# Performance work log

Hardware: AMD Instinct MI355X
Metric: run time of the kernel (lower is better)

## Reference

```python
"""Hybrid YOCO-style decoder trunk: DEPTH layers over all SEQ positions, all causal.

Layers 0..DEPTH//2-1 (mixer A): x += S5(rmsnorm(x)), a diagonal complex
state-space layer with a GELU/GLU output.
After the last A layer, one shared K/V (k1, k2, v with key RMS-norm) is computed
from rmsnorm(x).
Layers DEPTH//2..DEPTH-1 (mixer B): x += DiffAttn(rmsnorm(x)). Each B layer has
its own queries and attends to the shared K/V. Logits use QK-norm and a shared
T5 relative-position bias.
Every layer then applies x += ConvFFN(rmsnorm(x)), a gated MLP with a causal
depthwise width-3 conv, followed by
x += sigmoid(rmsnorm(x) W_gate[i]) * (p[i] W_proj[i]).

Inputs:  x (BATCH, SEQ, D_MODEL), p (DEPTH, BATCH, SEQ, PLE_DIM), weights.
Output:  (BATCH, SEQ, D_MODEL).
"""
import math
import jax, jax.numpy as jnp
from jax import lax

D_MODEL = 1024
BATCH = 16
SEQ = 2048
DEPTH = 4

N_A_LAYERS = DEPTH // 2
N_B_LAYERS = DEPTH - N_A_LAYERS
PLE_DIM = 256
SSM_DIM = D_MODEL
SSM_GROUP_DIM = 16
SSM_GROUPS = SSM_DIM // SSM_GROUP_DIM
SSM_STATE = 64
SSM_CHUNK = 128
N_HEADS = 8
HEAD_DIM = 64
Q_BLOCK = 128
REL_BUCKETS = 32
REL_MAX_EXACT = REL_BUCKETS // 2
REL_MAX_DIST = 128
D_FF = 2816
CONV_WIDTH = 3
NEG_INF = -1e30
EPS = 1e-6


def rms_norm(x, g):
    xf = x.astype(jnp.float32)
    y = xf * lax.rsqrt(jnp.mean(xf * xf, axis=-1, keepdims=True) + EPS)
    return (y * g.astype(jnp.float32)).astype(x.dtype)


def _ssm_combine(e_i, e_j):
    ar_i, ai_i, br_i, bi_i = e_i
    ar_j, ai_j, br_j, bi_j = e_j
    return (ar_j * ar_i - ai_j * ai_i,
            ar_j * ai_i + ai_j * ar_i,
            ar_j * br_i - ai_j * bi_i + br_j,
            ar_j * bi_i + ai_j * br_i + bi_j)


def s5_mixer(h, w_in, log_dt, lam_re, lam_im, b_re, b_im, c_re, c_im, d_skip, w_glu):
    f32 = jnp.float32
    bsz, seqlen, _ = h.shape
    u = h @ w_in
    dt = jnp.exp(log_dt.astype(f32))[:, None]
    lr = lam_re.astype(f32)
    li = lam_im.astype(f32)
    mag = jnp.exp(lr * dt)
    ab_r = mag * jnp.cos(li * dt)
    ab_i = mag * jnp.sin(li * dt)
    den = lr * lr + li * li
    f_r = ((ab_r - 1.0) * lr + ab_i * li) / den
    f_i = (ab_i * lr - (ab_r - 1.0) * li) / den
    br = b_re.astype(f32)
    bi = b_im.astype(f32)
    bb_r = f_r[..., None] * br - f_i[..., None] * bi
    bb_i = f_r[..., None] * bi + f_i[..., None] * br
    cr = c_re.astype(f32)
    ci = c_im.astype(f32)
    n_chunks = seqlen // SSM_CHUNK
    uc = u.astype(f32).reshape(bsz, n_chunks, SSM_CHUNK, SSM_GROUPS, SSM_GROUP_DIM)
    uc = uc.transpose(1, 2, 0, 3, 4)
    a_shape = (SSM_CHUNK, bsz, SSM_GROUPS, SSM_STATE)
    a_r = jnp.broadcast_to(ab_r, a_shape)
    a_i = jnp.broadcast_to(ab_i, a_shape)

    def chunk_step(carry, u_chunk):
        x_r0, x_i0 = carry
        bu_r = jnp.einsum("tbgc,gpc->tbgp", u_chunk, bb_r)
        bu_i = jnp.einsum("tbgc,gpc->tbgp", u_chunk, bb_i)
        pw_r, pw_i, s_r, s_i = lax.associative_scan(
            _ssm_combine, (a_r, a_i, bu_r, bu_i), axis=0)
        x_r = s_r + pw_r * x_r0 - pw_i * x_i0
        x_i = s_i + pw_r * x_i0 + pw_i * x_r0
        y = (jnp.einsum("tbgp,gcp->tbgc", x_r, cr)
             - jnp.einsum("tbgp,gcp->tbgc", x_i, ci))
        return (x_r[-1], x_i[-1]), y

    zeros = jnp.zeros((bsz, SSM_GROUPS, SSM_STATE), f32)
    _, ys = lax.scan(chunk_step, (zeros, zeros), uc)
    y = ys.transpose(2, 0, 1, 3, 4).reshape(bsz, seqlen, SSM_DIM)
    y = y + d_skip.astype(f32) * u.astype(f32)
    g = jax.nn.gelu(y).astype(h.dtype)
    val, gate = jnp.split(g @ w_glu, 2, axis=-1)
    return val * jax.nn.sigmoid(gate)


def t5_causal_bucket(rel):
    n = jnp.maximum(-rel, 0)
    nf = jnp.maximum(n, REL_MAX_EXACT).astype(jnp.float32)
    large = REL_MAX_EXACT + (jnp.log(nf / REL_MAX_EXACT)
                             / math.log(REL_MAX_DIST / REL_MAX_EXACT)
                             * (REL_BUCKETS - REL_MAX_EXACT)).astype(jnp.int32)
    large = jnp.minimum(large, REL_BUCKETS - 1)
    return jnp.where(n < REL_MAX_EXACT, n, large)


def shared_kv(x, kv_norm, kv_w, k_norm):
    bsz, seqlen, _ = x.shape
    kv = rms_norm(x, kv_norm) @ kv_w
    nk = 2 * N_HEADS * HEAD_DIM
    k = rms_norm(kv[..., :nk].reshape(bsz, seqlen, N_HEADS, 2, HEAD_DIM), k_norm)
    v = kv[..., nk:].reshape(bsz, seqlen, N_HEADS, 2 * HEAD_DIM)
    return k, v


def diff_attention(h, k, v, rel_bias, w_q, q_norm, lq1, lk1, lq2, lk2, subln, w_o, lam_init):
    f32 = jnp.float32
    bsz, seqlen, _ = h.shape
    q = rms_norm((h @ w_q).reshape(bsz, seqlen, N_HEADS, 2, HEAD_DIM), q_norm)
    lam = (jnp.exp(jnp.sum(lq1.astype(f32) * lk1.astype(f32)))
           - jnp.exp(jnp.sum(lq2.astype(f32) * lk2.astype(f32))) + lam_init)
    scale = HEAD_DIM ** -0.5
    n_blocks = seqlen // Q_BLOCK
    qb = q.reshape(bsz, n_blocks, Q_BLOCK, N_HEADS, 2, HEAD_DIM).transpose(1, 0, 2, 3, 4, 5)
    k_pos = jnp.arange(seqlen)

    def block(args):
        idx, qc = args
        q_pos = idx * Q_BLOCK + jnp.arange(Q_BLOCK)
        rel = k_pos[None, :] - q_pos[:, None]
        bias = rel_bias[t5_causal_bucket(rel)].astype(f32).transpose(2, 0, 1)
        s = jnp.einsum("bqhcd,bkhcd->bhcqk", qc, k).astype(f32) * scale
        s = s + bias[None, :, None]
        s = jnp.where(rel <= 0, s, NEG_INF)
        pm = jax.nn.softmax(s, axis=-1)
        attn = pm[:, :, 0] - lam * pm[:, :, 1]
        return jnp.einsum("bhqk,bkhe->bqhe", attn.astype(v.dtype), v)

    o = lax.map(block, (jnp.arange(n_blocks), qb))
    o = o.transpose(1, 0, 2, 3, 4).reshape(bsz, seqlen, N_HEADS, 2 * HEAD_DIM)
    o = rms_norm(o, subln) * (1.0 - lam_init)
    return o.reshape(bsz, seqlen, N_HEADS * 2 * HEAD_DIM) @ w_o


def conv_ffn(h, w_up, conv_w, conv_b, w_down):
    up = h @ w_up
    seqlen = up.shape[1]
    padded = jnp.pad(up, ((0, 0), (CONV_WIDTH - 1, 0), (0, 0)))
    c = conv_b
    for j in range(CONV_WIDTH):
        c = c + conv_w[j] * padded[:, j:j + seqlen]
    g, val = jnp.split(c, 2, axis=-1)
    return (jax.nn.gelu(g) * val) @ w_down


def setup_inputs(seed: int = 0) -> dict:
    key = jax.random.key(seed)
    ks = iter(jax.random.split(key, 40))
    f32 = jnp.float32

    def nrm(shape, scale):
        return jax.random.normal(next(ks), shape, f32) * scale

    def gain(shape):
        return 1.0 + nrm(shape, 0.05)

    na, nb = N_A_LAYERS, N_B_LAYERS
    lam_im = jnp.pi * jnp.arange(SSM_STATE, dtype=f32)
    return {
        "x": nrm((BATCH, SEQ, D_MODEL), 1.0),
        "p": nrm((DEPTH, BATCH, SEQ, PLE_DIM), 1.0),
        "ssm_norm": gain((na, D_MODEL)),
        "ssm_w_in": nrm((na, D_MODEL, SSM_DIM), D_MODEL ** -0.5),
        "ssm_log_dt": jax.random.uniform(next(ks), (na, SSM_GROUPS), f32,
                                         math.log(1e-3), math.log(1e-1)),
        "ssm_lambda_re": -0.5 + nrm((na, SSM_GROUPS, SSM_STATE), 0.01),
        "ssm_lambda_im": lam_im + nrm((na, SSM_GROUPS, SSM_STATE), 0.01),
        "ssm_b_re": nrm((na, SSM_GROUPS, SSM_STATE, SSM_GROUP_DIM), SSM_GROUP_DIM ** -0.5),
        "ssm_b_im": nrm((na, SSM_GROUPS, SSM_STATE, SSM_GROUP_DIM), SSM_GROUP_DIM ** -0.5),
        "ssm_c_re": nrm((na, SSM_GROUPS, SSM_GROUP_DIM, SSM_STATE), SSM_STATE ** -0.5),
        "ssm_c_im": nrm((na, SSM_GROUPS, SSM_GROUP_DIM, SSM_STATE), SSM_STATE ** -0.5),
        "ssm_d": nrm((na, SSM_DIM), 0.5),
        "ssm_w_glu": nrm((na, SSM_DIM, 2 * D_MODEL), SSM_DIM ** -0.5),
        "kv_norm": gain((D_MODEL,)),
        "kv_w": nrm((D_MODEL, 2 * N_HEADS * HEAD_DIM + N_HEADS * 2 * HEAD_DIM), D_MODEL ** -0.5),
        "k_norm": gain((HEAD_DIM,)),
        "attn_norm": gain((nb, D_MODEL)),
        "attn_w_q": nrm((nb, D_MODEL, 2 * N_HEADS * HEAD_DIM), D_MODEL ** -0.5),
        "q_norm": gain((nb, HEAD_DIM)),
        "lambda_q1": nrm((nb, HEAD_DIM), 0.1),
        "lambda_k1": nrm((nb, HEAD_DIM), 0.1),
        "lambda_q2": nrm((nb, HEAD_DIM), 0.1),
        "lambda_k2": nrm((nb, HEAD_DIM), 0.1),
        "subln": gain((nb, 2 * HEAD_DIM)),
        "attn_w_o": nrm((nb, N_HEADS * 2 * HEAD_DIM, D_MODEL), (N_HEADS * 2 * HEAD_DIM) ** -0.5),
        "rel_bias": nrm((REL_BUCKETS, N_HEADS), 0.5),
        "ffn_norm": gain((DEPTH, D_MODEL)),
        "ffn_w_up": nrm((DEPTH, D_MODEL, 2 * D_FF), D_MODEL ** -0.5),
        "ffn_conv_w": nrm((DEPTH, CONV_WIDTH, 2 * D_FF), CONV_WIDTH ** -0.5),
        "ffn_conv_b": nrm((DEPTH, 2 * D_FF), 0.02),
        "ffn_w_down": nrm((DEPTH, D_FF, D_MODEL), D_FF ** -0.5),
        "ple_norm": gain((DEPTH, D_MODEL)),
        "ple_w_gate": nrm((DEPTH, D_MODEL, D_MODEL), D_MODEL ** -0.5),
        "ple_w_proj": nrm((DEPTH, PLE_DIM, D_MODEL), PLE_DIM ** -0.5),
    }


def reference(x, p, ssm_norm, ssm_w_in, ssm_log_dt, ssm_lambda_re, ssm_lambda_im,
              ssm_b_re, ssm_b_im, ssm_c_re, ssm_c_im, ssm_d, ssm_w_glu,
              kv_norm, kv_w, k_norm, attn_norm, attn_w_q, q_norm,
              lambda_q1, lambda_k1, lambda_q2, lambda_k2, subln, attn_w_o, rel_bias,
              ffn_norm, ffn_w_up, ffn_conv_w, ffn_conv_b, ffn_w_down,
              ple_norm, ple_w_gate, ple_w_proj):
    k = v = None
    for i in range(DEPTH):
        if i < N_A_LAYERS:
            h = rms_norm(x, ssm_norm[i])
            x = x + s5_mixer(h, ssm_w_in[i], ssm_log_dt[i], ssm_lambda_re[i], ssm_lambda_im[i],
                             ssm_b_re[i], ssm_b_im[i], ssm_c_re[i], ssm_c_im[i],
                             ssm_d[i], ssm_w_glu[i])
        else:
            if i == N_A_LAYERS:
                k, v = shared_kv(x, kv_norm, kv_w, k_norm)
            j = i - N_A_LAYERS
            lam_init = 0.8 - 0.6 * math.exp(-0.3 * i)
            h = rms_norm(x, attn_norm[j])
            x = x + diff_attention(h, k, v, rel_bias, attn_w_q[j], q_norm[j],
                                   lambda_q1[j], lambda_k1[j], lambda_q2[j], lambda_k2[j],
                                   subln[j], attn_w_o[j], lam_init)
        h = rms_norm(x, ffn_norm[i])
        x = x + conv_ffn(h, ffn_w_up[i], ffn_conv_w[i], ffn_conv_b[i], ffn_w_down[i])
        gate = jax.nn.sigmoid(rms_norm(x, ple_norm[i]) @ ple_w_gate[i])
        x = x + gate * (p[i] @ ple_w_proj[i])
    return x
```

## Files before the change

### kernel.hip

```cpp
#include <hip/hip_runtime.h>
#include <hip/hip_cooperative_groups.h>
#include <stdint.h>
#include <stdio.h>
#include <string.h>
namespace cg = cooperative_groups;

typedef unsigned short bf16_t;
typedef short bf16x8 __attribute__((ext_vector_type(8)));
typedef float f32x4 __attribute__((ext_vector_type(4)));
typedef unsigned int u32x4 __attribute__((ext_vector_type(4)));
typedef unsigned int u32x2 __attribute__((ext_vector_type(2)));
typedef unsigned long long rss_t;
#define RSS_SCALE 16777216.f
#define LAS __attribute__((address_space(3)))

#ifndef REPMASK
#define REPMASK 0
#endif
#ifndef MK_SINGLE
#define MK_SINGLE 1
#endif

#define NTHR 512
#define LDS_BYTES 139264
// ... 469 lines not shown
        asm volatile("" ::: "memory");
        const int row = m0 + ROWL(m);
#pragma unroll
        for (int n = 0; n < 4; ++n) {
          const int tt = wc * 4 + n;
          const u32x2 uu = *(const u32x2*)(ugg + (size_t)row * 256 + tt * 16 + lq * 4);
          f32x4 y = acc[m][n];
          y[0] += dv[0] * bflo(uu.x); y[1] += dv[1] * bfhi(uu.x); y[2] += dv[2] * bflo(uu.y); y[3] += dv[3] * bfhi(uu.y);
          u32x2 o; o.x = pack2(gelu_t(y[0]), gelu_t(y[1])); o.y = pack2(gelu_t(y[2]), gelu_t(y[3]));
          *(u32x2*)(gyp + (size_t)(row * 16 + tt) * 1024 + g * 16 + lq * 4) = o;
        }
      }
    }
  }
}

__device__ __forceinline__ void ph_wglu(const bf16_t* gyp, const bf16_t* Wt, bf16_t* xbp, rss_t* rso, char* smem) {
  LANE_IDS
  RowPlain ar{gyp, 1024};
  for (int t = blockIdx.x; t < 128 * 8; t += gridDim.x) {
    int mt, nt; tile_map(t, 128, 8, mt, nt); const int m0 = mt * 256, n0 = nt * 256;
    f32x4 acc[8][4]; zero_acc(acc);
    kloop(acc, ar, Wt, 1024, m0, n0, 16, smem);
    EPI_IDS
    const int oc = ((n0 + wc * 64) >> 1) + lq * 8;
    u32x4 xq[2];
#pragma unroll
    for (int m = 0; m < 2; ++m) xq[m] = *(const u32x4*)(xbp + (size_t)(m0 + ROWL(m)) * 1024 + oc);
#pragma unroll
    for (int m = 0; m < 8; ++m) {
      const int row = m0 + ROWL(m);
      const size_t rowoff = (size_t)row * 1024;
      asm volatile("" ::: "memory");
      const u32x4 xr = xq[m & 1];
      f32x4 xa = (f32x4){bflo(xr.x), bfhi(xr.x), bflo(xr.y), bfhi(xr.y)}, xc = (f32x4){bflo(xr.z), bfhi(xr.z), bflo(xr.w), bfhi(xr.w)};
#pragma unroll
      for (int r = 0; r < 4; ++r) { xa[r] += acc[m][0][r] * sigm(acc[m][1][r]); xc[r] += acc[m][2][r] * sigm(acc[m][3][r]); }
      u32x4 o; o.x = pack2(xa[0], xa[1]); o.y = pack2(xa[2], xa[3]); o.z = pack2(xc[0], xc[1]); o.w = pack2(xc[2], xc[3]);
      *(u32x4*)(xbp + rowoff + oc) = o;
      float ss = sq4(xa) + sq4(xc);
      if (m + 2 < 8) xq[m & 1] = *(const u32x4*)(xbp + (size_t)(m0 + ROWL(m + 2)) * 1024 + oc);
      ss += __shfl_xor(ss, 16); ss += __shfl_xor(ss, 32);
      if (lq == 0) RSS_ADD(rso + row, ss);
    }
  }
}

__device__ __forceinline__ void ph_resid(const bf16_t* A, int K, const bf16_t* Bt, bf16_t* xbp, rss_t* rso, char* smem) {
  LANE_IDS
  RowPlain ar{A, K};
  for (int t = blockIdx.x; t < 128 * 4; t += gridDim.x) {
    int mt, nt; tile_map(t, 128, 4, mt, nt); const int m0 = mt * 256, n0 = nt * 256;
    f32x4 acc[8][4]; zero_acc(acc);
    kloop(acc, ar, Bt, K, m0, n0, K >> 6, smem);
    EPI_IDS
    u32x4 xq[2][2];
#pragma unroll
    for (int m = 0; m < 2; ++m)
#pragma unroll
      for (int p = 0; p < 2; ++p) xq[m][p] = *(const u32x4*)(xbp + (size_t)(m0 + ROWL(m)) * 1024 + n0 + COLP(p));
#pragma unroll
    for (int m = 0; m < 8; ++m) {
      const int row = m0 + ROWL(m);
      const size_t rowoff = (size_t)row * 1024;
      float ss = 0.f;
      asm volatile("" ::: "memory");
#pragma unroll
      for (int p = 0; p < 2; ++p) {
        const int oc = n0 + COLP(p);
        const u32x4 xr = xq[m & 1][p];
        f32x4 xa = acc[m][2 * p], xc = acc[m][2 * p + 1];
        xa[0] += bflo(xr.x); xa[1] += bfhi(xr.x); xa[2] += bflo(xr.y); xa[3] += bfhi(xr.y);
        xc[0] += bflo(xr.z); xc[1] += bfhi(xr.z); xc[2] += bflo(xr.w); xc[3] += bfhi(xr.w);
        u32x4 o; o.x = pack2(xa[0], xa[1]); o.y = pack2(xa[2], xa[3]); o.z = pack2(xc[0], xc[1]); o.w = pack2(xc[2], xc[3]);
        *(u32x4*)(xbp + rowoff + oc) = o;
        ss += sq4(xa) + sq4(xc);
      }
      if (m + 2 < 8) {
#pragma unroll
        for (int p = 0; p < 2; ++p) xq[m & 1][p] = *(const u32x4*)(xbp + (size_t)(m0 + ROWL(m + 2)) * 1024 + n0 + COLP(p));
      }
      ss += __shfl_xor(ss, 16); ss += __shfl_xor(ss, 32);
      if (lq == 0) RSS_ADD(rso + row, ss);
    }
  }
}

__device__ __forceinline__ void ph_halo_proj(const bf16_t* xbp, const rss_t* rs, const bf16_t* WupTp, float* halop, const bf16_t* pbf, const bf16_t* WpjTp, bf16_t* pj, char* smem) {
  LANE_IDS
  for (int t = blockIdx.x; t < 44; t += gridDim.x) {
    f32x4 acc[8][4]; zero_acc(acc);
    const int nt = t >> 1, kh = t & 1, m0 = 0, n0 = nt * 256;
    RowHalo ar{xbp, kh * 8};
    kloop(acc, ar, WupTp + kh * 512, 1024, m0, n0, 8, smem);
    EPI_IDS
#pragma unroll
    for (int m = 0; m < 8; ++m) {
      const int r = m0 + ROWL(m);
      int tok = 256 * (r >> 1) - 2 + (r & 1); tok = tok < 0 ? 0 : tok;
      const float rstd = RSTD(rs, tok);
#pragma unroll
      for (int n = 0; n < 4; ++n) *(f32x4*)(halop + (size_t)kh * 256 * 5632 + (size_t)r * 5632 + n0 + COLP(n >> 1) + (n & 1) * 4) = acc[m][n] * rstd;
    }
  }
}
__device__ __forceinline__ void ph_proj(const bf16_t* pbf, const bf16_t* WpjTp, bf16_t* pj, char* smem) {
  LANE_IDS
  for (int t = gridDim.x - 1 - blockIdx.x; t < 512; t += gridDim.x) {
    f32x4 acc[8][4]; zero_acc(acc);
    int mt, nt; tile_map(t, 128, 4, mt, nt); const int m0 = mt * 256, n0 = nt * 256;
    RowPlain ar{pbf, 256};
    kloop(acc, ar, WpjTp, 256, m0, n0, 4, smem);
    EPI_IDS
#pragma unroll
    for (int m = 0; m < 8; ++m) {
      const size_t rowoff = (size_t)(m0 + ROWL(m)) * 1024;
#pragma unroll
      for (int p = 0; p < 2; ++p) {
        const f32x4 a0 = acc[m][2 * p], a1 = acc[m][2 * p + 1];
        u32x4 o; o.x = pack2(a0[0], a0[1]); o.y = pack2(a0[2], a0[3]); o.z = pack2(a1[0], a1[1]); o.w = pack2(a1[2], a1[3]);
        *(u32x4*)(pj + rowoff + n0 + COLP(p)) = o;
      }
    }
  }
}

__device__ __forceinline__ void ph_up(const bf16_t* xbp, const rss_t* rs, const bf16_t* WupTp, const float* halop, const float* convw, const float* convb, bf16_t* actp, char* smem) {
  LANE_IDS
  RowPlain ar{xbp, 1024};
  bf16_t* st = (bf16_t*)(smem + 1024);
  for (int t = blockIdx.x; t < 128 * 22; t += gridDim.x) {
    int mt, nt; tile_map(t, 128, 22, mt, nt); const int m0 = mt * 256, n0 = nt * 256;
    f32x4 acc[8][4]; zero_acc(acc);
    kloop(acc, ar, WupTp, 1024, m0, n0, 16, smem);
    EPI_IDS
#pragma unroll
    for (int m = 0; m < 8; ++m) {
      const float rstd = RSTD(rs, m0 + ROWL(m));
#pragma unroll
      for (int p = 0; p < 2; ++p) {
        const f32x4 v0 = acc[m][2 * p] * rstd, v1 = acc[m][2 * p + 1] * rstd;
        u32x4 o; o.x = pack2(v0[0], v0[1]); o.y = pack2(v0[2], v0[3]); o.z = pack2(v1[0], v1[1]); o.w = pack2(v1[2], v1[3]);
        *(u32x4*)(st + (2 + ROWL(m)) * 256 + COLP(p)) = o;
      }
    }
    {
      const int j = tid >> 8, col = tid & 255;
      float hv = 0.f;
      if ((m0 & 2047) != 0) hv = halop[(size_t)(2 * mt + j) * 5632 + n0 + col] + halop[(size_t)256 * 5632 + (size_t)(2 * mt + j) * 5632 + n0 + col];
      st[j * 256 + col] = f2bf(hv);
    }
    __syncthreads();
    {
      const int cp = tid & 31, rg = tid >> 5;
      const int hc = nt * 128 + 4 * cp;
      float wg[3][4], wv[3][4], bg[4], bv[4];
#pragma unroll
      for (int j = 0; j < 3; ++j) {
        const f32x4 a = *(const f32x4*)(convw + j * 5632 + hc), c = *(const f32x4*)(convw + j * 5632 + 2816 + hc);
#pragma unroll
        for (int e = 0; e < 4; ++e) { wg[j][e] = a[e]; wv[j][e] = c[e]; }
      }
      {
        const f32x4 a = *(const f32x4*)(convb + hc), c = *(const f32x4*)(convb + 2816 + hc);
#pragma unroll
        for (int e = 0; e < 4; ++e) { bg[e] = a[e]; bv[e] = c[e]; }
      }
      const int r0 = rg * 16;
      u32x2 g2 = *(const u32x2*)(st + (r0) * 256 + 4 * cp), v2 = *(const u32x2*)(st + (r0) * 256 + 128 + 4 * cp);
      u32x2 g1 = *(const u32x2*)(st + (r0 + 1) * 256 + 4 * cp), v1 = *(const u32x2*)(st + (r0 + 1) * 256 + 128 + 4 * cp);
#pragma unroll 4
      for (int r = 0; r < 16; ++r) {
        const u32x2 g0 = *(const u32x2*)(st + (r0 + r + 2) * 256 + 4 * cp), v0 = *(const u32x2*)(st + (r0 + r + 2) * 256 + 128 + 4 * cp);
        float o4[4];
#pragma unroll
        for (int e = 0; e < 4; ++e) {
          const uint32_t wg2 = (e < 2) ? g2.x : g2.y, wg1 = (e < 2) ? g1.x : g1.y, wg0 = (e < 2) ? g0.x : g0.y;
          const uint32_t wv2 = (e < 2) ? v2.x : v2.y, wv1 = (e < 2) ? v1.x : v1.y, wv0 = (e < 2) ? v0.x : v0.y;
          const float a2 = (e & 1) ? bfhi(wg2) : bflo(wg2), a1 = (e & 1) ? bfhi(wg1) : bflo(wg1), a0 = (e & 1) ? bfhi(wg0) : bflo(wg0);
          const float c2 = (e & 1) ? bfhi(wv2) : bflo(wv2), c1 = (e & 1) ? bfhi(wv1) : bflo(wv1), c0 = (e & 1) ? bfhi(wv0) : bflo(wv0);
          const float cg = bg[e] + wg[0][e] * a2 + wg[1][e] * a1 + wg[2][e] * a0;
          const float cv = bv[e] + wv[0][e] * c2 + wv[1][e] * c1 + wv[2][e] * c0;
          o4[e] = gelu_t(cg) * cv;
        }
        u32x2 o; o.x = pack2(o4[0], o4[1]); o.y = pack2(o4[2], o4[3]);
        *(u32x2*)(actp + (size_t)(m0 + r0 + r) * 2816 + hc) = o;
        g2 = g1; g1 = g0; v2 = v1; v1 = v0;
      }
    }
  }
}

__device__ __forceinline__ void ph_ple(const bf16_t* xbp, const rss_t* rs, const bf16_t* WgtTp, float* xout, bf16_t* xnx, rss_t* rso, bool last, char* smem) {
  LANE_IDS
  RowPlain ar{xbp, 1024};
  for (int t = blockIdx.x; t < 128 * 4; t += gridDim.x) {
    int mt, nt; tile_map(t, 128, 4, mt, nt); const int m0 = mt * 256, n0 = nt * 256;
    f32x4 acc[8][4]; zero_acc(acc);
    kloop(acc, ar, WgtTp, 1024, m0, n0, 16, smem);
    EPI_IDS
    u32x4 xq[2][2], pq[2][2]; float rq[2];
#pragma unroll
    for (int m = 0; m < 2; ++m) {
      rq[m] = RSTD(rs, m0 + ROWL(m));
#pragma unroll
      for (int p = 0; p < 2; ++p) {
        xq[m][p] = *(const u32x4*)(xbp + (size_t)(m0 + ROWL(m)) * 1024 + n0 + COLP(p));
        pq[m][p] = *(const u32x4*)(xnx + (size_t)(m0 + ROWL(m)) * 1024 + n0 + COLP(p));
      }
    }
#pragma unroll
    for (int m = 0; m < 8; ++m) {
      const int row = m0 + ROWL(m);
      const size_t rowoff = (size_t)row * 1024;
      float ss = 0.f;
      asm volatile("" ::: "memory");
      const float rstd = rq[m & 1];
#pragma unroll
      for (int p = 0; p < 2; ++p) {
        const int oc = n0 + COLP(p);
        const u32x4 xr = xq[m & 1][p];
        const u32x4 pp = pq[m & 1][p];
        const f32x4 g0 = acc[m][2 * p], g1 = acc[m][2 * p + 1];
        f32x4 xa, xc;
        xa[0] = bflo(xr.x) + sigm(g0[0] * rstd) * bflo(pp.x);
        xa[1] = bfhi(xr.x) + sigm(g0[1] * rstd) * bfhi(pp.x);
        xa[2] = bflo(xr.y) + sigm(g0[2] * rstd) * bflo(pp.y);
        xa[3] = bfhi(xr.y) + sigm(g0[3] * rstd) * bfhi(pp.y);
        xc[0] = bflo(xr.z) + sigm(g1[0] * rstd) * bflo(pp.z);
        xc[1] = bfhi(xr.z) + sigm(g1[1] * rstd) * bfhi(pp.z);
        xc[2] = bflo(xr.w) + sigm(g1[2] * rstd) * bflo(pp.w);
        xc[3] = bfhi(xr.w) + sigm(g1[3] * rstd) * bfhi(pp.w);
        if (last) { *(f32x4*)(xout + rowoff + oc) = xa; *(f32x4*)(xout + rowoff + oc + 4) = xc; }
        else {
          u32x4 o; o.x = pack2(xa[0], xa[1]); o.y = pack2(xa[2], xa[3]); o.z = pack2(xc[0], xc[1]); o.w = pack2(xc[2], xc[3]);
          *(u32x4*)(xnx + rowoff + oc) = o;
          ss += sq4(xa) + sq4(xc);
        }
      }
      if (m + 2 < 8) {
        rq[m & 1] = RSTD(rs, m0 + ROWL(m + 2));
#pragma unroll
        for (int p = 0; p < 2; ++p) {
          xq[m & 1][p] = *(const u32x4*)(xbp + (size_t)(m0 + ROWL(m + 2)) * 1024 + n0 + COLP(p));
          pq[m & 1][p] = *(const u32x4*)(xnx + (size_t)(m0 + ROWL(m + 2)) * 1024 + n0 + COLP(p));
        }
      }
      if (!last) {
        ss += __shfl_xor(ss, 16); ss += __shfl_xor(ss, 32);
        if (lq == 0) RSS_ADD(rso + row, ss);
      }
    }
  }
}

__device__ __forceinline__ void ph_kvq(const bf16_t* xbp, const rss_t* rs, const bf16_t* Wt, int NT, int coloff, const float* knorm, const float* qnorm,
                       bf16_t* Kbp, bf16_t* Vtp, bf16_t* Qbp, char* smem) {
  LANE_IDS
  RowPlain ar{xbp, 1024};
  const float qscale = 0.125f * 1.4426950408889634f;
  for (int t = blockIdx.x; t < 128 * NT; t += gridDim.x) {
    int mt, nt; tile_map(t, 128, NT, mt, nt); const int m0 = mt * 256, n0 = nt * 256;
    f32x4 acc[8][4]; zero_acc(acc);
    kloop(acc, ar, Wt, 1024, m0, n0, 16, smem);
    EPI_IDS
    const int cw = coloff + n0 + wc * 64;
#pragma unroll
    for (int m = 0; m < 8; ++m) {
      const int tok = m0 + ROWL(m);
      const float rstd = RSTD(rs, tok);
      f32x4 v[4];
      float ss = 0.f;
#pragma unroll
      for (int n = 0; n < 4; ++n) { v[n] = acc[m][n] * rstd; ss += sq4(v[n]); }
      if (cw >= 1024 && cw < 2048) {
        const int b = tok >> 11, tt = tok & 2047;
#pragma unroll
        for (int n = 0; n < 4; ++n)
#pragma unroll
          for (int r = 0; r < 4; ++r) {
            const int j = cw - 1024 + (n >> 1) * 32 + lq * 8 + (n & 1) * 4 + r;
            Vtp[((size_t)(b * 1024 + j)) * 2048 + tt] = f2bf(v[n][r]);
          }
      } else {
        ss += __shfl_xor(ss, 16); ss += __shfl_xor(ss, 32);
        const bool isq = cw >= 2048;
        const float hn = rsqrtf(ss * (1.f / 64.f) + EPSF) * (isq ? qscale : 1.f);
        const float* gn = isq ? qnorm : knorm;
        bf16_t* dst = isq ? (Qbp + (size_t)tok * 1024 + (cw - 2048)) : (Kbp + (size_t)tok * 1024 + cw);
#pragma unroll
        for (int p = 0; p < 2; ++p) {
          const int d0 = p * 32 + lq * 8;
          const f32x4 g0 = *(const f32x4*)(gn + d0), g1 = *(const f32x4*)(gn + d0 + 4);
          const f32x4 a0 = v[2 * p] * hn * g0, a1 = v[2 * p + 1] * hn * g1;
          u32x4 o; o.x = pack2(a0[0], a0[1]); o.y = pack2(a0[2], a0[3]); o.z = pack2(a1[0], a1[1]); o.w = pack2(a1[2], a1[3]);
          *(u32x4*)(dst + d0) = o;
        }
      }
    }
  }
}

#define ATT_COMPUTE(KT_, KST_) do { \
_Pragma("unroll") \
      for (int hf = 0; hf < 2; ++hf) { \
        const int key0 = (KT_) * 64 + hf * 32; \
        if (key0 > q0 + widu * 16 + 15) break;     \
        const char* Ks = KST_ + hf * 32 * 272; \
        const char* Vs = KST_ + 17408 + hf * 64; \
        const bool far = (q0 + widu * 16 - (key0 + 31)) >= 128;       \
        const bool diag = key0 + 31 > q0 + widu * 16;                \
        const float bfar = tab[128]; \
        float bias[2][4]; \
        if (!far) { \
_Pragma("unroll") \
          for (int nf = 0; nf < 2; ++nf) \
_Pragma("unroll") \
            for (int r = 0; r < 4; ++r) { \
              const int dist = qpos - (key0 + lq * 8 + nf * 4 + r); \
              const int idx = dist < 0 ? 0 : (dist > 128 ? 128 : dist); \
              bias[nf][r] = (diag && dist < 0) ? -1e30f : tab[idx]; \
            } \
        } else { \
_Pragma("unroll") \
          for (int nf = 0; nf < 2; ++nf) \
_Pragma("unroll") \
            for (int r = 0; r < 4; ++r) bias[nf][r] = 0.f; \
        } \
        bf16x8 pk[2]; \
_Pragma("unroll") \
        for (int c = 0; c < 2; ++c) { \
            \
          f32x4 sacc[2]; \
_Pragma("unroll") \
          for (int nf = 0; nf < 2; ++nf) { \
            f32x4 a;     \
            if (far) { const float kc = bfar - mb[c]; a = (f32x4){kc, kc, kc, kc}; } \
            else a = (f32x4){bias[nf][0] - mb[c], bias[nf][1] - mb[c], bias[nf][2] - mb[c], bias[nf][3] - mb[c]}; \
_Pragma("unroll") \
            for (int ks = 0; ks < 2; ++ks) { \
              const bf16x8 kf = *(const bf16x8*)(Ks + (8 * (lr >> 2) + 4 * nf + (lr & 3)) * 272 + (c * 64 + ks * 32 + lq * 8) * 2);     \
              a = __builtin_amdgcn_mfma_f32_16x16x32_bf16(kf, qf[c][ks], a, 0, 0, 0); \
            } \
            sacc[nf] = a; \
          } \
_Pragma("unroll") \
          for (int nf = 0; nf < 2; ++nf) \
_Pragma("unroll") \
            for (int r = 0; r < 4; ++r) sacc[nf][r] = __builtin_amdgcn_exp2f(sacc[nf][r]);     \
          union { uint32_t u[4]; bf16x8 v; } cvt; \
          cvt.u[0] = pack2(sacc[0][0], sacc[0][1]); cvt.u[1] = pack2(sacc[0][2], sacc[0][3]); \
          cvt.u[2] = pack2(sacc[1][0], sacc[1][1]); cvt.u[3] = pack2(sacc[1][2], sacc[1][3]); \
          pk[c] = cvt.v; \
        } \
          \
_Pragma("unroll") \
        for (int ef = 0; ef < 8; ++ef) { \
          const bf16x8 vfv = *(const bf16x8*)(Vs + (ef * 16 + lr) * 144 + lq * 16); \
          oacc[0][ef] = __builtin_amdgcn_mfma_f32_16x16x32_bf16(vfv, pk[0], oacc[0][ef], 0, 0, 0); \
          oacc[1][ef] = __builtin_amdgcn_mfma_f32_16x16x32_bf16(vfv, pk[1], oacc[1][ef], 0, 0, 0); \
        } \
          \
        oaccl[0] = __builtin_amdgcn_mfma_f32_16x16x32_bf16(onesf, pk[0], oaccl[0], 0, 0, 0); \
        oaccl[1] = __builtin_amdgcn_mfma_f32_16x16x32_bf16(onesf, pk[1], oaccl[1], 0, 0, 0); \
      } \
      } while (0)
__device__ __forceinline__ void ph_attn(const bf16_t* Qin, bf16_t* Oout, const bf16_t* Kbp, const bf16_t* Vtp, const float* tabgp, const float* knorm, const float* lq1, const float* lk1,
                        const float* lq2, const float* lk2, const float* subln, int Lidx, char* smc) {
  LANE_IDS
  const int lq = lane >> 4, lr = lane & 15;
  const int widu = __builtin_amdgcn_readfirstlane(wid);
  bf16x8 onesf;
#pragma unroll
  for (int e = 0; e < 8; ++e) onesf[e] = (short)0x3F80;
  float* tab = (float*)smc;
  char* stg = smc + 1024;
  float s1 = 0.f, s2 = 0.f, kmax = 0.f;
  for (int d = 0; d < 64; ++d) { s1 += lq1[d] * lk1[d]; s2 += lq2[d] * lk2[d]; kmax = fmaxf(kmax, fabsf(knorm[d])); }
  asm volatile("" : "+s"(Lidx));
  const float lam_init = (Lidx == 2) ? 0.47071302f : 0.55605820f;
  const float lam = expf(s1) - expf(s2) + lam_init;
  const float osc = 1.f - lam_init;
  const float kb = 8.08f * kmax;
  for (int w = blockIdx.x; w < 2048; w += gridDim.x) {
    const int i8 = w & 255, k8 = w >> 8, xcd = i8 & 7, slot = i8 >> 3, jq = slot & 15;
    const int bh = xcd + 8 * (2 * k8 + (slot >> 4));
    const int qb = (k8 & 1) ? (15 - jq) : jq;
    const int b = bh >> 3, h = bh & 7;
    const int q0 = qb * 128, tb = b * 2048;
    const int qpos = q0 + wid * 16 + lr;
    const bf16_t* kbase = Kbp + (size_t)tb * 1024 + h * 128;
    const bf16_t* vbase = Vtp + (size_t)(b * 8 + h) * 128 * 2048;
    const int nkt = 2 * (qb + 1);
    u32x4 kr0[2], vr0[2], kr1[2], vr1[2];
    if (tid < 130) tab[tid] = tabgp[h * 132 + tid];
    bf16x8 qf[2][2];
    float mb[2];
#pragma unroll
    for (int c = 0; c < 2; ++c) {
      float ss = 0.f;
#pragma unroll
      for (int ks = 0; ks < 2; ++ks) {
        const u32x4 qq = *(const u32x4*)(Qin + (size_t)(tb + qpos) * 1024 + h * 128 + c * 64 + ks * 32 + lq * 8);
        union { u32x4 u; bf16x8 v; } cv; cv.u = qq; qf[c][ks] = cv.v;
        ss += bflo(qq.x) * bflo(qq.x) + bfhi(qq.x) * bfhi(qq.x) + bflo(qq.y) * bflo(qq.y) + bfhi(qq.y) * bfhi(qq.y)
            + bflo(qq.z) * bflo(qq.z) + bfhi(qq.z) * bfhi(qq.z) + bflo(qq.w) * bflo(qq.w) + bfhi(qq.w) * bfhi(qq.w);
      }
      ss += __shfl_xor(ss, 16); ss += __shfl_xor(ss, 32);
      mb[c] = sqrtf(ss) * kb;
    }
#define ATT_LOAD(KR, VR, ST) do { _Pragma("unroll") for (int i = 0; i < 2; ++i) { const int v = tid + 512 * i; \
      KR[i] = *(const u32x4*)(kbase + (size_t)((ST) * 64 + (v >> 4)) * 1024 + (v & 15) * 8); \
      VR[i] = *(const u32x4*)(vbase + (size_t)(v >> 3) * 2048 + (ST) * 64 + (v & 7) * 8); } } while (0)
#define ATT_WRITE(KR, VR, BUF) do { char* Kn_ = stg + (BUF) * 35840; _Pragma("unroll") for (int i = 0; i < 2; ++i) { const int v = tid + 512 * i; \
      *(u32x4*)(Kn_ + (v >> 4) * 272 + (v & 15) * 16) = KR[i]; \
      *(u32x4*)(Kn_ + 17408 + (v >> 3) * 144 + (v & 7) * 16) = VR[i]; } } while (0)
    ATT_LOAD(kr0, vr0, 0);
    ATT_LOAD(kr1, vr1, 1);
    ATT_WRITE(kr0, vr0, 0);
    if (nkt > 2) ATT_LOAD(kr0, vr0, 2);
    __syncthreads();
    const float bmax = tab[129];
    mb[0] += bmax; mb[1] += bmax;
    f32x4 oacc[2][8];
#pragma unroll
    for (int c = 0; c < 2; ++c)
#pragma unroll
      for (int e = 0; e < 8; ++e) oacc[c][e] = (f32x4){0.f, 0.f, 0.f, 0.f};
    f32x4 oaccl[2] = {(f32x4){0.f, 0.f, 0.f, 0.f}, (f32x4){0.f, 0.f, 0.f, 0.f}};
    for (int kt = 0; kt < nkt; kt += 2) {
      ATT_COMPUTE(kt, stg);
      ATT_WRITE(kr1, vr1, 1);
      if (kt + 3 < nkt) ATT_LOAD(kr1, vr1, kt + 3);
      __syncthreads();
      ATT_COMPUTE(kt + 1, (stg + 35840));
      if (kt + 2 < nkt) ATT_WRITE(kr0, vr0, 0);
      if (kt + 4 < nkt) ATT_LOAD(kr0, vr0, kt + 4);
      __syncthreads();
    }
#undef ATT_LOAD
#undef ATT_WRITE
    const float l0 = oaccl[0][0], l1 = oaccl[1][0];
    const float i0 = 1.f / l0, i1 = lam / l1;
    float ss = 0.f;
#pragma unroll
    for (int e = 0; e < 8; ++e) {
      oacc[0][e] = oacc[0][e] * i0 - oacc[1][e] * i1;
      ss += sq4(oacc[0][e]);
    }
    ss += __shfl_xor(ss, 16); ss += __shfl_xor(ss, 32);
    const float rn = rsqrtf(ss * (1.f / 128.f) + EPSF) * osc;
#pragma unroll
    for (int e = 0; e < 8; ++e) {
      const f32x4 gv = *(const f32x4*)(subln + e * 16 + lq * 4);
      const f32x4 o = oacc[0][e] * rn * gv;
      u32x2 wv; wv.x = pack2(o[0], o[1]); wv.y = pack2(o[2], o[3]);
      *(u32x2*)(Oout + (size_t)(tb + qpos) * 1024 + h * 128 + e * 16 + lq * 4) = wv;
    }
  }
}

#define XB_TMO      128
#define XB_XCNT(j)  (256  + 64 * (j))
#define XB_XSUB(j)  (1280 + 64 * (j))
#define XB_XGEN(j)  (2304 + 64 * (j))
#define XB_TOP      3328
#define XB_TOPGEN   3392
#define XCD_BAR_WORDS 3456
#define XB_SPIN_CAP (1u << 18)

__device__ __forceinline__ unsigned xb_ld(unsigned* p)              { return __hip_atomic_load(p, __ATOMIC_RELAXED, __HIP_MEMORY_SCOPE_AGENT); }
__device__ __forceinline__ unsigned xb_add(unsigned* p, unsigned v) { return __hip_atomic_fetch_add(p, v, __ATOMIC_RELAXED, __HIP_MEMORY_SCOPE_AGENT); }
__device__ __forceinline__ unsigned xb_xcc_id() { return (unsigned)__builtin_amdgcn_s_getreg((3 << 11) | 20) & 0xFu; }
#define XB_SPIN(cond, bar) do { unsigned _sp = 0; while (cond) { __builtin_amdgcn_s_sleep(1); \
    if ((++_sp & 255u) == 0u) { if (xb_ld(&(bar)[XB_TMO])) break; if (_sp > XB_SPIN_CAP) { atomicAdd(&(bar)[XB_TMO], 1u); break; } } } } while (0)

struct XcdBarrier {
    unsigned* bar; unsigned x;
    volatile LAS unsigned* st;
};

__device__ __forceinline__ XcdBarrier xcd_barrier_post(unsigned* bar, volatile LAS unsigned* st) {
    XcdBarrier b; b.bar = bar; b.x = xb_xcc_id(); b.st = st;
    if (threadIdx.x == 0) (void)xb_add(&bar[XB_XCNT(b.x)], 1u);
    return b;
}
__device__ __forceinline__ void xcd_barrier_complete(unsigned* bar, unsigned x, unsigned& nloc, unsigned& nx) {
    const unsigned G = gridDim.x * gridDim.y * gridDim.z;
    unsigned sum, cnt, mine, sp = 0u;
    for (;;) {
        sum = 0u; cnt = 0u; mine = 0u;
#pragma unroll
        for (unsigned j = 0; j < 16; ++j) { const unsigned c = xb_ld(&bar[XB_XCNT(j)]); sum += c; cnt += (c > 0u) ? 1u : 0u; mine = (j == x) ? c : mine; }
        if (sum == G) break;
        __builtin_amdgcn_s_sleep(1);
        if ((++sp & 255u) == 0u) { if (xb_ld(&bar[XB_TMO])) break; if (sp > XB_SPIN_CAP) { atomicAdd(&bar[XB_TMO], 1u); break; } }
    }
    nloc = mine > 0u ? mine : 1u; nx = cnt > 0u ? cnt : 1u;
}

__device__ __forceinline__ void xcd_barrier(const XcdBarrier& b) {
    asm volatile("s_waitcnt vmcnt(0)" ::: "memory");
    __syncthreads();
    if (threadIdx.x == 0) {
        unsigned* bar = b.bar;
        __builtin_amdgcn_s_waitcnt(0);
        unsigned nloc = b.st[0], nx = b.st[1];
        if (nloc == 0u) { xcd_barrier_complete(bar, b.x, nloc, nx); b.st[0] = nloc; b.st[1] = nx; }
        const unsigned old = xb_add(&bar[XB_XSUB(b.x)], 1u);
        const unsigned gen = old / nloc;
        if (old + 1u == (gen + 1u) * nloc) {
            __builtin_amdgcn_fence(__ATOMIC_RELEASE, "agent");
            asm volatile("s_waitcnt vmcnt(0)" ::: "memory");
            const unsigned og = xb_add(&bar[XB_TOP], 1u);
            const unsigned tg = og / nx;
            if (og + 1u == (tg + 1u) * nx) xb_add(&bar[XB_TOPGEN], 1u);
            else XB_SPIN(xb_ld(&bar[XB_TOPGEN]) == tg, bar);
            __builtin_amdgcn_fence(__ATOMIC_ACQUIRE, "agent");
            xb_add(&bar[XB_XGEN(b.x)], 1u);
            asm volatile("s_waitcnt vmcnt(0)" ::: "memory");
        } else {
            XB_SPIN(xb_ld(&bar[XB_XGEN(b.x)]) == gen, bar);
            __builtin_amdgcn_fence(__ATOMIC_ACQUIRE, "agent");
            asm volatile("s_waitcnt vmcnt(0)" ::: "memory");
        }
    }
    __syncthreads();
}

#define PHASE_PTRS int z = 0; asm volatile("" : "+s"(z)); char* ws = P.ws + z; const float* const* in = P.in + z; float* x = P.out + z; (void)ws; (void)in; (void)x;
#define WinT ((bf16_t*)(ws + OFF_WIN))
#define WgluT ((bf16_t*)(ws + OFF_WGLU))
#define PT ((bf16_t*)(ws + OFF_PT))
#define YT ((bf16_t*)(ws + OFF_YT))
#define WkvqT ((bf16_t*)(ws + OFF_WKVQ))
#define WoT ((bf16_t*)(ws + OFF_WO))
#define WupT ((bf16_t*)(ws + OFF_WUP))
#define WdnT ((bf16_t*)(ws + OFF_WDN))
#define WgtT ((bf16_t*)(ws + OFF_WGT))
#define WpjT ((bf16_t*)(ws + OFF_WPJ))
#define a16 ((float*)(ws + OFF_SMALL))
#define tabg ((float*)(ws + OFF_SMALL + 65536))
#define SSMC ((float*)(ws + OFF_SMALL + 3584 * 1024))
#define OFF_BAR (OFF_SMALL + 3840 * 1024)
#define ROWSS(v) ((rss_t*)(ws + OFF_SMALL + 131072) + (size_t)(v) * 32768)
#define PBF ((bf16_t*)(ws + OFF_PBF))
#define XBCUR ((bf16_t*)(ws + ((L & 1) ? OFF_XB1 : OFF_XB0)))
#define XBNXT ((bf16_t*)(ws + ((L & 1) ? OFF_XB0 : OFF_XB1)))
#define ug ((bf16_t*)(ws + OFF_UG))
#define S_ ((float*)(ws + OFF_S))
#define Xc ((bf16_t*)(ws + OFF_XC))
#define gy ((bf16_t*)(ws + OFF_GY))
#define Kb ((bf16_t*)(ws + OFF_K))
#define Vt ((bf16_t*)(ws + OFF_VT))
#define QO ((bf16_t*)(ws + OFF_QO))
#define act ((bf16_t*)(ws + OFF_ACT))
#define halo ((float*)(ws + OFF_HALO))
__global__ void __launch_bounds__(NTHR, 2) yoco_mega(Params P) {
  extern __shared__ __attribute__((aligned(1024))) char smraw[];
  float* smf = (float*)smraw;
  volatile LAS unsigned* bst = (volatile LAS unsigned*)(LAS char*)(smraw + 139200);
  if (threadIdx.x == 0) { bst[0] = 0u; bst[1] = 0u; }
  __syncthreads();
  XcdBarrier gbar; gbar.bar = (unsigned*)(P.ws + OFF_BAR); gbar.x = 0; gbar.st = bst;
  if (P.coop) gbar = xcd_barrier_post((unsigned*)(P.ws + OFF_BAR), bst);
  if (P.ph_lo == 0 && blockIdx.x < 64) {
    PHASE_PTRS
    int tid_ = threadIdx.x; asm volatile("" : "+v"(tid_));
    if (tid_ < 128) ssm_consts(in[4], in[5], in[6], SSMC, a16, tid_ >> 6, blockIdx.x, tid_ & 63);
    __threadfence();
  }
  for (int ph = P.ph_lo; ph < P.ph_hi; ++ph) {
    const int L = ph / 10, s = ph % 10;
    const bool isA = L < 2;
    const int j = L - 2;
    const int nrep = ((REPMASK >> s) & 1) ? 2 : 1;
    for (int rep = 0; rep < nrep; ++rep) {
    if ((s == 0 && L == 0) || (s == 9 && L < 3)) {
      PHASE_PTRS
      const int LP = (s == 0) ? 0 : L + 1;
      const bool pA = LP < 2; const int jp = LP - 2;
      if (s == 9) ph_ple(XBCUR, ROWSS(3 * L + 2), WgtT, x, XBNXT, ROWSS(3 * L + 3), false, smraw);
      if (LP == 0) prep_x(in[0], (bf16_t*)(ws + OFF_XB0), ROWSS(0));
      prep_p(in[1] + (size_t)LP * 32768 * 256, PBF);
      if (pA) prep_ssm(SSMC + (size_t)LP * 16384, in[7] + (size_t)LP * 65536, in[8] + (size_t)LP * 65536,
                       in[9] + (size_t)LP * 65536, in[10] + (size_t)LP * 65536, PT, YT, smf);
      else if (jp == 0) prep_bias(in[25], tabg);
#pragma unroll 1
      for (int mi = 0; mi < 7; ++mi) {
        const float* src = nullptr; const float* gain = nullptr; bf16_t* dst = nullptr; int K = 1024, N = 1024, Nsub = 1024, mode = 0;
        if (mi == 0) { src = in[27] + (size_t)LP * 1024 * 5632; N = 5632; Nsub = 5632; dst = WupT; gain = in[26] + LP * 1024; mode = 2; }
        else if (mi == 1) { src = in[30] + (size_t)LP * 2816 * 1024; K = 2816; dst = WdnT; mode = 3; }
        else if (mi == 2) { if (LP != 0) continue; src = in[32]; dst = WgtT; gain = in[31]; mode = 3; }
        else if (mi == 3) { src = in[33] + (size_t)LP * 256 * 1024; K = 256; dst = WpjT; mode = 3; }
        else if (pA) {
          if (mi == 4) { src = in[3] + (size_t)LP * 1024 * 1024; dst = WinT; gain = in[2] + LP * 1024; mode = 3; }
          else if (mi == 5) { src = in[12] + (size_t)LP * 1024 * 2048; N = 2048; Nsub = 2048; dst = WgluT; mode = 1; }
          else continue;
        } else {
          if (mi == 4) { src = in[24] + (size_t)jp * 1024 * 1024; dst = WoT; mode = 3; }
          else if (mi == 5) { src = in[17] + (size_t)jp * 1024 * 1024; dst = WkvqT + (jp == 0 ? (size_t)2048 * 1024 : 0); gain = in[16] + jp * 1024; mode = 3; }
          else if (jp == 0) { src = in[14]; N = 2048; Nsub = 2048; dst = WkvqT; gain = in[13]; mode = 3; }
          else continue;
        }
        prep_mat(src, K, N, Nsub, dst, gain, mode, smf);
      }
    } else if (s == 1) {
      PHASE_PTRS
      if (isA) ph_win(XBCUR, ROWSS(3 * L), WinT, ug, smraw);
      else ph_kvq(XBCUR, ROWSS(3 * L), WkvqT, j == 0 ? 12 : 4, j == 0 ? 0 : 2048, in[15], in[18] + j * 64, Kb, Vt, QO, smraw);
      if (L >= 1) prep_mat(in[32] + (size_t)L * 1024 * 1024, 1024, 1024, 1024, WgtT, in[31] + L * 1024, 3, smf);
    } else if (s == 2) {
      PHASE_PTRS
      if (isA) ph_ssm_fused(ug, PT, YT, a16 + (size_t)L * 8192, Xc, in[11] + L * 1024, gy, smraw);
      else ph_attn(QO, (rep + 1 < nrep) ? (bf16_t*)(ws + 400 * MIB) : QO, Kb, Vt, tabg, in[15], in[19] + j * 64, in[20] + j * 64, in[21] + j * 64, in[22] + j * 64, in[23] + j * 128,
                   L, smraw);
    } else if (s == 3) {
      PHASE_PTRS
      ;
    } else if (s == 4) {
      PHASE_PTRS
      ;
    } else if (s == 5) {
      PHASE_PTRS
      if (isA) ph_wglu(gy, WgluT, XBCUR, ROWSS(3 * L + 1), smraw);
    } else if (s == 6) {
      PHASE_PTRS
      ph_halo_proj(XBCUR, ROWSS(3 * L + 1), WupT, halo, PBF, WpjT, XBNXT, smraw);
      ph_proj(PBF, WpjT, XBNXT, smraw);
    } else if (s == 7) {
      PHASE_PTRS
      ph_up(XBCUR, ROWSS(3 * L + 1), WupT, halo, in[28] + (size_t)L * 3 * 5632, in[29] + (size_t)L * 5632, act, smraw);
    } else if (s == 9) {
      PHASE_PTRS
      ph_ple(XBCUR, ROWSS(3 * L + 2), WgtT, x, XBNXT, ROWSS(3 * L + 3), true, smraw);
    }
    if (nrep > 1 && rep == 0 && P.coop) xcd_barrier(gbar);
    }
    if ((s == 3 && !isA) || s == 8) {
      PHASE_PTRS
      const bool dn = s == 8;
      ph_resid(dn ? act : QO, dn ? 2816 : 1024, dn ? WdnT : WoT, XBCUR, ROWSS(3 * L + (dn ? 2 : 1)), smraw);
    }
    if (P.coop && ph + 1 < P.ph_hi && !(!isA && (s == 4 || s == 5)) && !(isA && (s == 3 || s == 4)) && !(s == 0 && L > 0)) {
      if (P.coop == 2) cg::this_grid().sync();
      xcd_barrier(gbar);
      if (REPMASK & 1024) xcd_barrier(gbar);
    }
  }
}

extern "C" void kernel_launch(void* const* d_in, const int* in_sizes, int n_in, void* d_out, int out_size, void* d_ws, size_t ws_size,
                              hipStream_t stream) {
  static int grid_blocks = 0;
  if (!grid_blocks) {
    int dev = 0, cus = 0, per_cu = 0;
    (void)hipGetDevice(&dev);
    (void)hipDeviceGetAttribute(&cus, hipDeviceAttributeMultiprocessorCount, dev);
    if (hipFuncSetAttribute((const void*)yoco_mega, hipFuncAttributeMaxDynamicSharedMemorySize, LDS_BYTES) != hipSuccess)
      fprintf(stderr, "hipFuncSetAttribute(MaxDynamicSharedMemorySize) failed\n");
    (void)hipOccupancyMaxActiveBlocksPerMultiprocessor(&per_cu, (const void*)yoco_mega, NTHR, LDS_BYTES);
    if (per_cu < 1) { fprintf(stderr, "occupancy query says %d blocks/CU\n", per_cu); per_cu = 1; }
    if (per_cu > 1) per_cu = 1;
    grid_blocks = cus * per_cu;
    if (ws_size < WS_NEED) fprintf(stderr, "workspace too small: %zu < %llu\n", ws_size, (unsigned long long)WS_NEED);
  }
  Params P;
  memset(&P, 0, sizeof(P));
  for (int i = 0; i < 34; ++i) P.in[i] = (const float*)d_in[i];
  P.out = (float*)d_out;
  P.ws = (char*)d_ws;
#if MK_SINGLE
  P.ph_lo = 0; P.ph_hi = 40; P.coop = 1;
  (void)hipMemsetAsync((char*)d_ws + OFF_BAR, 0, XCD_BAR_WORDS * 4, stream);
  void* args[] = {&P};
  hipError_t e = hipLaunchCooperativeKernel((void*)yoco_mega, dim3(grid_blocks), dim3(NTHR), args, LDS_BYTES, stream);
  if (e != hipSuccess) fprintf(stderr, "cooperative launch failed: %s (grid %d)\n", hipGetErrorString(e), grid_blocks);
#else
  for (int ph = 0; ph < 40; ++ph) {
    const int L = ph / 10, s = ph % 10;
    if (L >= 2 && (s == 4 || s == 5)) continue;
    P.ph_lo = ph; P.ph_hi = ph + 1; P.coop = 0;
    hipLaunchKernelGGL(yoco_mega, dim3(grid_blocks), dim3(NTHR), LDS_BYTES, stream, P);
  }
#endif
}
```

Before: 5.561 ms.

## Reschedule attention inner loop with staged LDS loads and scalar row sums

Restructures the attention tile compute so K and V fragment loads from LDS are split into stages. These loads are interleaved with the QK and PV MFMAs, with sched_barriers fixing the order, and the half-tile loop is kept rolled. The softmax denominator is now accumulated in fp32 registers and reduced with lane shuffles at the end, replacing the extra ones-vector MFMA per half-tile. The relative bias is added after the MFMA instead of seeding the accumulator. This trades compiler scheduling freedom and some VALU adds for fewer MFMAs and better load/compute overlap, and it slightly changes the rounding of the row sums.

```diff
diff --git a/kernel.hip b/kernel.hip
--- a/kernel.hip
+++ b/kernel.hip
@@ -795,15 +795,14 @@
 }
 
 #define ATT_COMPUTE(KT_, KST_) do { \
-_Pragma("unroll") \
+_Pragma("unroll 1") \
       for (int hf = 0; hf < 2; ++hf) { \
         const int key0 = (KT_) * 64 + hf * 32; \
-        if (key0 > q0 + widu * 16 + 15) break;     \
+        if (key0 > q0 + wid * 16 + 15) break;     \
         const char* Ks = KST_ + hf * 32 * 272; \
         const char* Vs = KST_ + 17408 + hf * 64; \
-        const bool far = (q0 + widu * 16 - (key0 + 31)) >= 128;       \
-        const bool diag = key0 + 31 > q0 + widu * 16;                \
-        const float bfar = tab[128]; \
+        const bool far = (q0 + wid * 16 - (key0 + 31)) >= 128;       \
+        const bool diag = key0 + 31 > q0 + wid * 16;                 \
         float bias[2][4]; \
         if (!far) { \
 _Pragma("unroll") \
@@ -818,54 +817,75 @@
 _Pragma("unroll") \
           for (int nf = 0; nf < 2; ++nf) \
 _Pragma("unroll") \
-            for (int r = 0; r < 4; ++r) bias[nf][r] = 0.f; \
-        } \
-        bf16x8 pk[2]; \
-_Pragma("unroll") \
-        for (int c = 0; c < 2; ++c) { \
-            \
-          f32x4 sacc[2]; \
-_Pragma("unroll") \
-          for (int nf = 0; nf < 2; ++nf) { \
-            f32x4 a;     \
-            if (far) { const float kc = bfar - mb[c]; a = (f32x4){kc, kc, kc, kc}; } \
-            else a = (f32x4){bias[nf][0] - mb[c], bias[nf][1] - mb[c], bias[nf][2] - mb[c], bias[nf][3] - mb[c]}; \
-_Pragma("unroll") \
-            for (int ks = 0; ks < 2; ++ks) { \
-              const bf16x8 kf = *(const bf16x8*)(Ks + (8 * (lr >> 2) + 4 * nf + (lr & 3)) * 272 + (c * 64 + ks * 32 + lq * 8) * 2);     \
-              a = __builtin_amdgcn_mfma_f32_16x16x32_bf16(kf, qf[c][ks], a, 0, 0, 0); \
-            } \
-            sacc[nf] = a; \
-          } \
-_Pragma("unroll") \
-          for (int nf = 0; nf < 2; ++nf) \
-_Pragma("unroll") \
-            for (int r = 0; r < 4; ++r) sacc[nf][r] = __builtin_amdgcn_exp2f(sacc[nf][r]);     \
-          union { uint32_t u[4]; bf16x8 v; } cvt; \
-          cvt.u[0] = pack2(sacc[0][0], sacc[0][1]); cvt.u[1] = pack2(sacc[0][2], sacc[0][3]); \
-          cvt.u[2] = pack2(sacc[1][0], sacc[1][1]); cvt.u[3] = pack2(sacc[1][2], sacc[1][3]); \
-          pk[c] = cvt.v; \
+            for (int r = 0; r < 4; ++r) bias[nf][r] = bfar; \
         } \
           \
-_Pragma("unroll") \
-        for (int ef = 0; ef < 8; ++ef) { \
-          const bf16x8 vfv = *(const bf16x8*)(Vs + (ef * 16 + lr) * 144 + lq * 16); \
-          oacc[0][ef] = __builtin_amdgcn_mfma_f32_16x16x32_bf16(vfv, pk[0], oacc[0][ef], 0, 0, 0); \
-          oacc[1][ef] = __builtin_amdgcn_mfma_f32_16x16x32_bf16(vfv, pk[1], oacc[1][ef], 0, 0, 0); \
+        __builtin_amdgcn_sched_barrier(0);     \
+        bf16x8 kfa[2][2], kfb[2][2]; \
+_Pragma("unroll") \
+        for (int nf = 0; nf < 2; ++nf) \
+_Pragma("unroll") \
+          for (int ks = 0; ks < 2; ++ks) \
+            kfa[nf][ks] = *(const bf16x8*)(Ks + (8 * (lr >> 2) + 4 * nf + (lr & 3)) * 272 + (ks * 32 + lq * 8) * 2);     \
+        __builtin_amdgcn_sched_barrier(0);     \
+        f32x4 sa[2], sb[2]; \
+_Pragma("unroll") \
+        for (int nf = 0; nf < 2; ++nf) { \
+          f32x4 a = (f32x4){0.f, 0.f, 0.f, 0.f}; \
+_Pragma("unroll") \
+          for (int ks = 0; ks < 2; ++ks) a = __builtin_amdgcn_mfma_f32_16x16x32_bf16(kfa[nf][ks], qf[0][ks], a, 0, 0, 0); \
+          sa[nf] = a; \
+_Pragma("unroll") \
+          for (int ks = 0; ks < 2; ++ks) \
+            kfb[nf][ks] = *(const bf16x8*)(Ks + (8 * (lr >> 2) + 4 * nf + (lr & 3)) * 272 + (64 + ks * 32 + lq * 8) * 2); \
         } \
-          \
-        oaccl[0] = __builtin_amdgcn_mfma_f32_16x16x32_bf16(onesf, pk[0], oaccl[0], 0, 0, 0); \
-        oaccl[1] = __builtin_amdgcn_mfma_f32_16x16x32_bf16(onesf, pk[1], oaccl[1], 0, 0, 0); \
+        __builtin_amdgcn_sched_barrier(0);     \
+        bf16x8 vfa[4], vfb[4]; \
+_Pragma("unroll") \
+        for (int nf = 0; nf < 2; ++nf) { \
+          f32x4 a = (f32x4){0.f, 0.f, 0.f, 0.f}; \
+_Pragma("unroll") \
+          for (int ks = 0; ks < 2; ++ks) a = __builtin_amdgcn_mfma_f32_16x16x32_bf16(kfb[nf][ks], qf[1][ks], a, 0, 0, 0); \
+          sb[nf] = a; \
+        } \
+_Pragma("unroll") \
+        for (int ef = 0; ef < 4; ++ef) vfa[ef] = *(const bf16x8*)(Vs + (ef * 16 + lr) * 144 + lq * 16); \
+        bf16x8 pk[2]; \
+        { float ps0 = 0.f, ps1 = 0.f; \
+_Pragma("unroll") \
+          for (int nf = 0; nf < 2; ++nf) \
+_Pragma("unroll") \
+            for (int r = 0; r < 4; ++r) { \
+              const float p0 = __builtin_amdgcn_exp2f(sa[nf][r] + (bias[nf][r] - mb[0]));     \
+              const float p1 = __builtin_amdgcn_exp2f(sb[nf][r] + (bias[nf][r] - mb[1])); \
+              sa[nf][r] = p0; sb[nf][r] = p1; ps0 += p0; ps1 += p1; \
+            } \
+          lrun[0] += ps0; lrun[1] += ps1; \
+          union { uint32_t u[4]; bf16x8 v; } cvt; \
+          cvt.u[0] = pack2(sa[0][0], sa[0][1]); cvt.u[1] = pack2(sa[0][2], sa[0][3]); cvt.u[2] = pack2(sa[1][0], sa[1][1]); cvt.u[3] = pack2(sa[1][2], sa[1][3]); \
+          pk[0] = cvt.v; \
+          cvt.u[0] = pack2(sb[0][0], sb[0][1]); cvt.u[1] = pack2(sb[0][2], sb[0][3]); cvt.u[2] = pack2(sb[1][0], sb[1][1]); cvt.u[3] = pack2(sb[1][2], sb[1][3]); \
+          pk[1] = cvt.v; } \
+        __builtin_amdgcn_sched_barrier(0);     \
+_Pragma("unroll") \
+        for (int ef = 0; ef < 4; ++ef) { \
+          oacc[0][ef] = __builtin_amdgcn_mfma_f32_16x16x32_bf16(vfa[ef], pk[0], oacc[0][ef], 0, 0, 0); \
+          oacc[1][ef] = __builtin_amdgcn_mfma_f32_16x16x32_bf16(vfa[ef], pk[1], oacc[1][ef], 0, 0, 0); \
+          vfb[ef] = *(const bf16x8*)(Vs + ((ef + 4) * 16 + lr) * 144 + lq * 16); \
+        } \
+        __builtin_amdgcn_sched_barrier(0);     \
+_Pragma("unroll") \
+        for (int ef = 0; ef < 4; ++ef) { \
+          oacc[0][ef + 4] = __builtin_amdgcn_mfma_f32_16x16x32_bf16(vfb[ef], pk[0], oacc[0][ef + 4], 0, 0, 0); \
+          oacc[1][ef + 4] = __builtin_amdgcn_mfma_f32_16x16x32_bf16(vfb[ef], pk[1], oacc[1][ef + 4], 0, 0, 0); \
+        } \
+        __builtin_amdgcn_sched_barrier(0); \
       } \
       } while (0)
 __device__ __forceinline__ void ph_attn(const bf16_t* Qin, bf16_t* Oout, const bf16_t* Kbp, const bf16_t* Vtp, const float* tabgp, const float* knorm, const float* lq1, const float* lk1,
                         const float* lq2, const float* lk2, const float* subln, int Lidx, char* smc) {
   LANE_IDS
   const int lq = lane >> 4, lr = lane & 15;
-  const int widu = __builtin_amdgcn_readfirstlane(wid);
-  bf16x8 onesf;
-#pragma unroll
-  for (int e = 0; e < 8; ++e) onesf[e] = (short)0x3F80;
   float* tab = (float*)smc;
   char* stg = smc + 1024;
   float s1 = 0.f, s2 = 0.f, kmax = 0.f;
@@ -914,13 +934,14 @@
     if (nkt > 2) ATT_LOAD(kr0, vr0, 2);
     __syncthreads();
     const float bmax = tab[129];
+    const float bfar = tab[128];
     mb[0] += bmax; mb[1] += bmax;
     f32x4 oacc[2][8];
 #pragma unroll
     for (int c = 0; c < 2; ++c)
 #pragma unroll
       for (int e = 0; e < 8; ++e) oacc[c][e] = (f32x4){0.f, 0.f, 0.f, 0.f};
-    f32x4 oaccl[2] = {(f32x4){0.f, 0.f, 0.f, 0.f}, (f32x4){0.f, 0.f, 0.f, 0.f}};
+    float lrun[2] = {0.f, 0.f};
     for (int kt = 0; kt < nkt; kt += 2) {
       ATT_COMPUTE(kt, stg);
       ATT_WRITE(kr1, vr1, 1);
@@ -933,7 +954,9 @@
     }
 #undef ATT_LOAD
 #undef ATT_WRITE
-    const float l0 = oaccl[0][0], l1 = oaccl[1][0];
+    float l0 = lrun[0], l1 = lrun[1];
+    l0 += __shfl_xor(l0, 16); l0 += __shfl_xor(l0, 32);
+    l1 += __shfl_xor(l1, 16); l1 += __shfl_xor(l1, 32);
     const float i0 = 1.f / l0, i1 = lam / l1;
     float ss = 0.f;
 #pragma unroll
```

Result: no change. 5.482 ms (-1.4%).
